# Performance work log

Measured on AMD Instinct MI355X. Metric: run time of the kernel, lower is better.

## Reference

```python
import jax, jax.numpy as jnp
from jax import lax
import numpy as np

D_MODEL = 1024
BATCH = 8
SEQ = 2048
DEPTH = 4

GRID_W = 64
CTX_LEN = 256
N_MOD = 6
MLA_H = 4
MLA_NOPE = 64
MLA_ROPE = 32
MLA_V = 64
MLA_Q_LORA = 256
MLA_KV_LORA = 128
Q_BLOCK = 128
ROPE_THETA = 10000.0
NA_H = 4
NA_D = 64
NA_W = NA_H * NA_D
NA_ROWS = 8
NA_COLS = 16
DN_H = 4
DN_D = 128
DN_W = DN_H * DN_D
DN_CONV = 5
DN_CHUNK = 64
DN_PROJ = 4 * DN_W + 4 * DN_H
IN_W = MLA_Q_LORA + MLA_KV_LORA + MLA_ROPE + 3 * NA_W + DN_PROJ
MIX_W = MLA_H * MLA_V + NA_W + DN_W
FFN_HIDDEN = -(-8 * D_MODEL // (3 * 256)) * 256
EPS = 1e-6


def rms_norm(x, g):
    xf = x.astype(jnp.float32)
    y = xf * lax.rsqrt(jnp.mean(xf * xf, axis=-1, keepdims=True) + EPS)
    return (y * g.astype(jnp.float32)).astype(x.dtype)


def l2_norm(x):
    xf = x.astype(jnp.float32)
    return xf * lax.rsqrt(jnp.sum(xf * xf, axis=-1, keepdims=True) + EPS)


def modulate(h, shift, scale):
    return h * (1 + scale) + shift


def split_in(p):
    sizes = [MLA_Q_LORA, MLA_KV_LORA, MLA_ROPE, NA_W, NA_W, NA_W, DN_PROJ]
    offs = [int(o) for o in np.cumsum(sizes)[:-1]]
    return jnp.split(p, offs, axis=-1)


def axial_rope_tables(n_tok):
    t = jnp.arange(n_tok)
    pos = jnp.stack([t // GRID_W, t % GRID_W], axis=-1).astype(jnp.float32)
    n_freq = MLA_ROPE // 4
    inv = jnp.power(ROPE_THETA, -jnp.arange(n_freq, dtype=jnp.float32) / n_freq)
    ang = pos[:, :, None] * inv
    return jnp.cos(ang), jnp.sin(ang)


def apply_axial_rope(x, cos, sin):
    B, T, H, R = x.shape
    xa = x.astype(jnp.float32).reshape(B, T, H, 2, 2, R // 4)
    x1, x2 = xa[..., 0, :], xa[..., 1, :]
    c, s = cos[None, :, None], sin[None, :, None]
    y = jnp.stack([x1 * c - x2 * s, x1 * s + x2 * c], axis=-2)
    return y.reshape(B, T, H, R).astype(x.dtype)


def softmax_attention(q, k, v, scale):
    s = jnp.einsum('bqhd,bkhd->bhqk', q, k).astype(jnp.float32) * scale
    p = jax.nn.softmax(s, axis=-1).astype(v.dtype)
    return jnp.einsum('bhqk,bkhd->bqhd', p, v)


def blocked_attention(q, k, v, scale):
    B, T, H, d = q.shape
    nb = T // Q_BLOCK
    qb = q.reshape(B, nb, Q_BLOCK, H, d).transpose(1, 0, 2, 3, 4)
    out = lax.map(lambda blk: softmax_attention(blk, k, v, scale), qb)
    return out.transpose(1, 0, 2, 3, 4).reshape(B, T, H, v.shape[-1])


def mla_mixer(q_c, kv_c, k_pe, cq_c, ckv_c, ck_pe, g_q, g_kv, w_q_up, w_kv_up, cos, sin, need_ctx):
    B, T, _ = q_c.shape
    scale = (MLA_NOPE + MLA_ROPE) ** -0.5

    def q_heads(qc):
        return (rms_norm(qc, g_q) @ w_q_up).reshape(qc.shape[0], qc.shape[1], MLA_H, MLA_NOPE + MLA_ROPE)

    def kv_heads(kvc, pe):
        kv = (rms_norm(kvc, g_kv) @ w_kv_up).reshape(kvc.shape[0], kvc.shape[1], MLA_H, MLA_NOPE + MLA_V)
        pe = jnp.broadcast_to(pe, kv.shape[:3] + (MLA_ROPE,))
        return jnp.concatenate([kv[..., :MLA_NOPE], pe], axis=-1), kv[..., MLA_NOPE:]

    q = q_heads(q_c)
    q = jnp.concatenate([q[..., :MLA_NOPE], apply_axial_rope(q[..., MLA_NOPE:], cos, sin)], axis=-1)
    k, v = kv_heads(kv_c, apply_axial_rope(k_pe[:, :, None, :], cos, sin))
    ck, cv = kv_heads(ckv_c, ck_pe[:, :, None, :])
    keys = jnp.concatenate([ck, k], axis=1)
    vals = jnp.concatenate([cv, v], axis=1)
    out = blocked_attention(q, keys, vals, scale).reshape(B, T, MLA_H * MLA_V)
    if not need_ctx:
        return out, None
    cq = q_heads(cq_c)
    c_out = softmax_attention(cq, ck, cv, scale).reshape(cq.shape[0], cq.shape[1], MLA_H * MLA_V)
    return out, c_out


def na_mixer(q, k, v, cq, ck, cv, rel_bias, need_ctx):
    B, T, _ = q.shape
    rows = T // GRID_W
    kh = min(NA_ROWS, rows)
    heads = lambda t: t.reshape(t.shape[0], t.shape[1], NA_H, NA_D)
    q, k, v, cq, ck, cv = heads(q), heads(k), heads(v), heads(cq), heads(ck), heads(cv)
    grid = lambda t: t.reshape(B, rows, GRID_W, NA_H, NA_D)
    qg, kg, vg = grid(q), grid(k), grid(v)
    r = jnp.arange(rows)
    row_idx = jnp.clip(r - kh // 2, 0, rows - kh)[:, None] + jnp.arange(kh)[None, :]
    kb, vb = kg[:, row_idx], vg[:, row_idx]
    col = jnp.arange(GRID_W)
    col_start = jnp.clip(col - NA_COLS // 2, 0, GRID_W - NA_COLS)
    col_ok = (col[None, :] >= col_start[:, None]) & (col[None, :] < col_start[:, None] + NA_COLS)
    dr_i = row_idx - r[:, None] + NA_ROWS - 1
    dc_i = jnp.clip(col[None, :] - col[:, None] + NA_COLS - 1, 0, 2 * NA_COLS - 2)
    bias = rel_bias[:, dr_i[:, None, :, None], dc_i[None, :, None, :]].astype(jnp.float32)
    scale = NA_D ** -0.5
    s_loc = jnp.einsum('brqhd,brjkhd->bhrqjk', qg, kb).astype(jnp.float32) * scale + bias
    s_loc = jnp.where(col_ok[:, None, :], s_loc, -jnp.inf).reshape(B, NA_H, rows, GRID_W, kh * GRID_W)
    s_ctx = jnp.einsum('brqhd,bchd->bhrqc', qg, ck).astype(jnp.float32) * scale
    p = jax.nn.softmax(jnp.concatenate([s_loc, s_ctx], axis=-1), axis=-1).astype(v.dtype)
    p_loc = p[..., :kh * GRID_W].reshape(B, NA_H, rows, GRID_W, kh, GRID_W)
    p_ctx = p[..., kh * GRID_W:]
    o = (jnp.einsum('bhrqjk,brjkhd->brqhd', p_loc, vb)
         + jnp.einsum('bhrqc,bchd->brqhd', p_ctx, cv)).reshape(B, T, NA_W)
    if not need_ctx:
        return o, None
    c_out = softmax_attention(cq, ck, cv, scale).reshape(cq.shape[0], cq.shape[1], NA_W)
    return o, c_out


def centred_depthwise_conv(x, w):
    K = w.shape[0]
    return lax.conv_general_dilated(x, w[:, None, :], window_strides=(1,), padding=[(K // 2, K // 2)],
                                    dimension_numbers=('NWC', 'WIO', 'NWC'), feature_group_count=x.shape[-1])


def chunk_gated_delta_rule(q, k, v, g, beta, state, with_out):
    f32 = jnp.float32
    B, T, H, dk = q.shape
    dv = v.shape[-1]
    N = T // DN_CHUNK

    def blocks(t):
        t = t.astype(f32).reshape((B, N, DN_CHUNK, H) + t.shape[3:])
        return jnp.moveaxis(t, 3, 1)

    q = blocks(q) * dk ** -0.5
    k, v, g, beta = blocks(k), blocks(v), blocks(g), blocks(beta)
    gc = jnp.cumsum(g, axis=-1)
    idx = jnp.arange(DN_CHUNK)
    lower = idx[:, None] >= idx[None, :]
    strict = idx[:, None] > idx[None, :]
    decay = jnp.exp(jnp.where(lower, gc[..., :, None] - gc[..., None, :], -jnp.inf))
    kb = k * beta[..., None]
    L = jnp.where(strict, jnp.einsum('bhnid,bhnjd->bhnij', kb, k) * decay, 0.0)
    eye = jnp.eye(DN_CHUNK, dtype=f32)
    tinv = lax.linalg.triangular_solve(L + eye, jnp.broadcast_to(eye, L.shape), left_side=True,
                                       lower=True, unit_diagonal=True)
    u = tinv @ (v * beta[..., None])
    w = tinv @ (kb * jnp.exp(gc)[..., None])
    k_tail = k * jnp.exp(gc[..., -1:] - gc)[..., None]
    g_last = jnp.exp(gc[..., -1])
    mv = lambda t: jnp.moveaxis(t, 2, 0)
    xs = (mv(u), mv(w), mv(k_tail), mv(g_last))
    if with_out:
        q_dec = q * jnp.exp(gc)[..., None]
        a_intra = jnp.einsum('bhnid,bhnjd->bhnij', q, k) * decay
        xs = xs + (mv(q_dec), mv(a_intra))

    def step(S, xn):
        v_new = xn[0] - xn[1] @ S
        S_new = S * xn[3][..., None, None] + jnp.swapaxes(xn[2], -1, -2) @ v_new
        if with_out:
            return S_new, xn[4] @ S + xn[5] @ v_new
        return S_new, None

    S, o = lax.scan(step, state.astype(f32), xs)
    if with_out:
        o = o.transpose(1, 0, 3, 2, 4).reshape(B, T, H, dv)
    return o, S


def gated_deltanet_mixer(p, pc, conv_w, a_log, dt_bias, g_out, need_ctx):
    def prep(t):
        B, T, _ = t.shape
        qkv = jax.nn.silu(centred_depthwise_conv(t[..., :3 * DN_W], conv_w))
        q, k, v = [s.reshape(B, T, DN_H, DN_D) for s in jnp.split(qkv, 3, axis=-1)]
        a = t[..., 4 * DN_W:4 * DN_W + 2 * DN_H].reshape(B, T, 2, DN_H).astype(jnp.float32)
        b = t[..., 4 * DN_W + 2 * DN_H:].reshape(B, T, 2, DN_H).astype(jnp.float32)
        g = -jnp.exp(a_log.astype(jnp.float32)) * jax.nn.softplus(a + dt_bias.astype(jnp.float32))
        return l2_norm(q), l2_norm(k), v, g, jax.nn.sigmoid(b)

    def direction(seq, d):
        q, k, v, g, beta = seq
        f = (lambda t: jnp.flip(t, axis=1)) if d == 1 else (lambda t: t)
        return f(q), f(k), f(v), f(g[:, :, d]), f(beta[:, :, d])

    lat, cseq = prep(p), prep(pc)
    B = p.shape[0]
    o_lat, o_ctx = 0.0, 0.0
    for d in range(2):
        s0 = jnp.zeros((B, DN_H, DN_D, DN_D), jnp.float32)
        oc, s_ctx = chunk_gated_delta_rule(*direction(cseq, d), s0, need_ctx)
        ol, _ = chunk_gated_delta_rule(*direction(lat, d), s_ctx, True)
        o_lat = o_lat + (jnp.flip(ol, axis=1) if d == 1 else ol)
        if need_ctx:
            o_ctx = o_ctx + (jnp.flip(oc, axis=1) if d == 1 else oc)

    def out_gate(o, t):
        z = t[..., 3 * DN_W:4 * DN_W].reshape(o.shape).astype(jnp.float32)
        return (rms_norm(o, g_out) * jax.nn.silu(z)).reshape(o.shape[0], o.shape[1], DN_W).astype(t.dtype)

    return out_gate(o_lat, p), (out_gate(o_ctx, pc) if need_ctx else None)


def swiglu(h, w_gate, w_up, w_down):
    return (jax.nn.silu(h @ w_gate) * (h @ w_up)) @ w_down


def setup_inputs(seed: int = 0) -> dict:
    key = jax.random.key(seed)
    ks = jax.random.split(key, 24)
    nrm = lambda k, shape, s: jax.random.normal(k, shape, jnp.float32) * s
    gain = lambda k, shape: 1.0 + 0.1 * jax.random.normal(k, shape, jnp.float32)
    dt = jnp.exp(jax.random.uniform(ks[15], (DEPTH, 2, DN_H), jnp.float32, np.log(1e-3), np.log(1e-1)))
    return {
        "x": nrm(ks[0], (BATCH, SEQ, D_MODEL), 1.0),
        "c": nrm(ks[1], (BATCH, D_MODEL), 1.0),
        "ctx": nrm(ks[2], (BATCH, CTX_LEN, D_MODEL), 1.0),
        "c_ctx": nrm(ks[3], (D_MODEL,), 1.0),
        "w_ada": nrm(ks[4], (DEPTH, D_MODEL, N_MOD * D_MODEL), 0.5 * D_MODEL ** -0.5),
        "b_ada": nrm(ks[5], (DEPTH, N_MOD * D_MODEL), 0.01),
        "g_mix": gain(ks[6], (DEPTH, D_MODEL)),
        "w_in": nrm(ks[7], (DEPTH, D_MODEL, IN_W), D_MODEL ** -0.5),
# ... rest of the reference not shown
```

## Files before the change

kernel.hip:

```cpp
#include <hip/hip_runtime.h>
#include <hip/hip_bf16.h>
#include <hip/hip_cooperative_groups.h>
#include <cstdio>
namespace cg = cooperative_groups;

#define DEVI __device__ __forceinline__
typedef unsigned short bf16_t;
typedef short bf16x8 __attribute__((ext_vector_type(8)));
typedef float f32x16 __attribute__((ext_vector_type(16)));

constexpr int M_LAT = 16384, M_CTX = 2048, M_ALL = 18432;
constexpr int DM = 1024, INW = 3248, INWP = 3328, FFN = 2816;
constexpr int C_MQ = 0, C_MKV = 256, C_MPE = 384, C_NQ = 416, C_NK = 672, C_NV = 928, C_DN = 1184;
constexpr int C_DZ = C_DN + 1536, C_DA = C_DN + 2048;

constexpr size_t OFF_WIN = 0;
constexpr size_t OFF_WOUT = OFF_WIN + (size_t)INWP * 1024 * 2;
constexpr size_t OFF_WGU = OFF_WOUT + (size_t)1024 * 1024 * 2;
constexpr size_t OFF_WDN = OFF_WGU + (size_t)2 * FFN * 1024 * 2;
constexpr size_t OFF_WQUP = OFF_WDN + (size_t)1024 * FFN * 2;
constexpr size_t OFF_WKVUP = OFF_WQUP + (size_t)384 * 256 * 2;
constexpr size_t OFF_MOD = OFF_WKVUP + (size_t)512 * 128 * 2;
constexpr size_t OFF_ROPE = OFF_MOD + (size_t)4 * 9 * 6144 * 4;
constexpr size_t OFF_X = OFF_ROPE + (size_t)2048 * 16 * 2 * 4;
// ... 432 lines not shown
#pragma unroll
      for (int nt = 0; nt < 2; ++nt)
#pragma unroll
        for (int r = 0; r < 16; ++r) {
          const int rl = wm * 64 + 4 * (lane >> 5) + mt * 32 + (r & 3) + 8 * (r >> 2);
          const int cl = wn * 64 + nt * 32 + ci;
          const float v = acc[mt][nt][r];
          sO[rl * 136 + cl] = f2bf(v);
          const int col = n0 + cl;
          if (col >= C_DA && col < C_DA + 16) AB[(size_t)(m0 + rl) * 16 + col - C_DA] = v;
        }
    __syncthreads();
#pragma unroll
    for (int e = 0; e < 8; ++e) {
      const int c = tid + 256 * e, rl = c >> 4, ch = c & 15;
      *(uint4*)(P + (size_t)(m0 + rl) * INWP + n0 + ch * 8) = *(const uint4*)(sO + rl * 136 + ch * 8);
    }
    bf16_t* NVT = (bf16_t*)(p.ws + OFF_NVT);
#pragma unroll
    for (int mt = 0; mt < 2; ++mt)
#pragma unroll
      for (int nt = 0; nt < 2; ++nt) {
        const int base = cbase + nt * 32;
        if (base >= C_NV && base < C_NV + 256) {
          const int hv = (base - C_NV) >> 6, dv = ((base - C_NV) & 63) + ci;
#pragma unroll
          for (int g = 0; g < 4; ++g) {
            const int row0 = rbase + mt * 32 + 8 * g;
            int bb, key0;
            if (row0 < M_LAT) { bb = row0 >> 11; key0 = 256 + (row0 & 2047); }
            else { bb = (row0 - M_LAT) >> 8; key0 = (row0 - M_LAT) & 255; }
            uint2 u;
            u.x = pack2(acc[mt][nt][4 * g + 0], acc[mt][nt][4 * g + 1]);
            u.y = pack2(acc[mt][nt][4 * g + 2], acc[mt][nt][4 * g + 3]);
            *(uint2*)(NVT + ((size_t)(bb * 4 + hv) * 64 + dv) * 2304 + key0) = u;
          }
        }
      }
  } else if (EPI == EPI_QUP) {
    bf16_t* QH = (bf16_t*)(p.ws + OFF_QH);
    const float* rc = (const float*)(p.ws + OFF_ROPE);
    const float* rsn = rc + 2048 * 16;
#pragma unroll
    for (int mt = 0; mt < 2; ++mt)
#pragma unroll
      for (int nt = 0; nt < 2; ++nt) {
        const int base = cbase + nt * 32;
        const bool rope = ((base % 96) == 64) && (m0 < M_LAT);
#pragma unroll
        for (int r = 0; r < 16; ++r) {
          int row = rbase + mt * 32 + (r & 3) + 8 * (r >> 2);
          float v = acc[mt][nt][r] * rsv[row - m0];
          float o = __shfl_xor(v, 8);
          if (rope) {
            int t = row & 2047;
            int a = ci >> 4, hf = (ci >> 3) & 1, j = ci & 7;
            float c = rc[t * 16 + a * 8 + j], s = rsn[t * 16 + a * 8 + j];
            v = hf ? (o * s + v * c) : (v * c - o * s);
          }
          QH[(size_t)row * 384 + base + ci] = f2bf(v);
        }
      }
  } else if (EPI == EPI_KVUP) {
    bf16_t* KA = (bf16_t*)(p.ws + OFF_KH);
    bf16_t* VT = (bf16_t*)(p.ws + OFF_VH);
#pragma unroll
    for (int mt = 0; mt < 2; ++mt)
#pragma unroll
      for (int nt = 0; nt < 2; ++nt) {
        const int base = cbase + nt * 32;
        const int h = base >> 7, cc = (base & 127) + ci;
#pragma unroll
        for (int g = 0; g < 4; ++g) {
          const int row0 = rbase + mt * 32 + 8 * g;
          int bb, key0;
          if (row0 < M_LAT) { bb = row0 >> 11; key0 = 256 + (row0 & 2047); }
          else { bb = (row0 - M_LAT) >> 8; key0 = (row0 - M_LAT) & 255; }
          float v0 = acc[mt][nt][4 * g + 0] * rsv[row0 - m0 + 0];
          float v1 = acc[mt][nt][4 * g + 1] * rsv[row0 - m0 + 1];
          float v2 = acc[mt][nt][4 * g + 2] * rsv[row0 - m0 + 2];
          float v3 = acc[mt][nt][4 * g + 3] * rsv[row0 - m0 + 3];
          if (cc < 64) {
            bf16_t* kp = KA + ((size_t)(bb * 4 + h) * 2304 + key0) * 96 + cc;
            kp[0] = f2bf(v0); kp[96] = f2bf(v1); kp[192] = f2bf(v2); kp[288] = f2bf(v3);
          } else {
            uint2 u;
            u.x = pack2(v0, v1);
            u.y = pack2(v2, v3);
            *(uint2*)(VT + ((size_t)(bb * 4 + h) * 64 + (cc - 64)) * 2304 + key0) = u;
          }
        }
      }
  } else if (EPI == EPI_RES) {
    float* X = (float*)(p.ws + OFF_X);
    const float* Xsrc = (l == 0 && gate_i == 2) ? (m0 < M_LAT ? p.x : p.ctx - (size_t)M_LAT * 1024) : X;
    const float* modl = (const float*)(p.ws + OFF_MOD) + (size_t)l * 9 * 6144 + gate_i * 1024;
#pragma unroll
    for (int mt = 0; mt < 2; ++mt)
#pragma unroll
      for (int nt = 0; nt < 2; ++nt)
#pragma unroll
        for (int r = 0; r < 16; ++r) {
          int row = rbase + mt * 32 + (r & 3) + 8 * (r >> 2);
          int col = cbase + nt * 32 + ci;
          int b = row < M_LAT ? (row >> 11) : 8;
          float g = modl[b * 6144 + col];
          size_t idx = (size_t)row * 1024 + col;
          X[idx] = Xsrc[idx] + g * acc[mt][nt][r];
        }
  } else if (EPI == EPI_GU) {
    bf16_t* ACT = (bf16_t*)(p.ws + OFF_P);
    bf16_t* sO = (bf16_t*)smem;
#pragma unroll
    for (int mt = 0; mt < 2; ++mt)
#pragma unroll
      for (int r = 0; r < 16; ++r) {
        const int rl = wm * 64 + 4 * (lane >> 5) + mt * 32 + (r & 3) + 8 * (r >> 2);
        float gt = acc[mt][0][r], up = acc[mt][1][r];
        float a = silu_f(gt) * up;
        sO[rl * 72 + wn * 32 + ci] = f2bf(a);
      }
    __syncthreads();
#pragma unroll
    for (int e = 0; e < 4; ++e) {
      const int c = tid + 256 * e, rl = c >> 3, ch = c & 7;
      *(uint4*)(ACT + (size_t)(m0 + rl) * FFN + (n0 >> 1) + ch * 8) = *(const uint4*)(sO + rl * 72 + ch * 8);
    }
  }
}

template <int EPI>
__device__ void gemm_wide(const Params& p, int l, const bf16_t* __restrict__ A, int lda,
                          const bf16_t* __restrict__ BT, int K, int m0, int n0, int gate_i, char* smem) {
  bf16_t* sA = (bf16_t*)smem;
  bf16_t* sB = sA + 128 * 72;
  const int tid = otid(), lane = tid & 63, w = tid >> 6, wm = w >> 1, wn = w & 1;
  const int lr = tid >> 3, lc = (tid & 7) * 8;
  const bf16_t* Ap = A + (size_t)(m0 + lr) * lda + lc;
  const bf16_t* Bp = BT + (size_t)(n0 + lr) * K + lc;
  uint4 ra0, ra1, ra2, ra3, rb0, rb1, rb2, rb3, rb4, rb5, rb6, rb7;
#define LOAD_AB()                                   \
  ra0 = *(const uint4*)(Ap);                        \
  ra1 = *(const uint4*)(Ap + (size_t)32 * lda);     \
  ra2 = *(const uint4*)(Ap + (size_t)64 * lda);     \
  ra3 = *(const uint4*)(Ap + (size_t)96 * lda);     \
  rb0 = *(const uint4*)(Bp);                        \
  rb1 = *(const uint4*)(Bp + (size_t)32 * K);       \
  rb2 = *(const uint4*)(Bp + (size_t)64 * K);       \
  rb3 = *(const uint4*)(Bp + (size_t)96 * K);       \
  rb4 = *(const uint4*)(Bp + (size_t)128 * K);      \
  rb5 = *(const uint4*)(Bp + (size_t)160 * K);      \
  rb6 = *(const uint4*)(Bp + (size_t)192 * K);      \
  rb7 = *(const uint4*)(Bp + (size_t)224 * K);
  LOAD_AB()
  f32x16 acc[2][4];
#pragma unroll
  for (int i = 0; i < 2; ++i)
#pragma unroll
    for (int j = 0; j < 4; ++j)
#pragma unroll
      for (int r = 0; r < 16; ++r) acc[i][j][r] = 0.f;
  const int nk = K / 64;
  for (int kt = 0; kt < nk; ++kt) {
    __syncthreads();
    *(uint4*)(sA + (lr + 0) * 72 + lc) = ra0;
    *(uint4*)(sA + (lr + 32) * 72 + lc) = ra1;
    *(uint4*)(sA + (lr + 64) * 72 + lc) = ra2;
    *(uint4*)(sA + (lr + 96) * 72 + lc) = ra3;
    *(uint4*)(sB + (lr + 0) * 72 + lc) = rb0;
    *(uint4*)(sB + (lr + 32) * 72 + lc) = rb1;
    *(uint4*)(sB + (lr + 64) * 72 + lc) = rb2;
    *(uint4*)(sB + (lr + 96) * 72 + lc) = rb3;
    *(uint4*)(sB + (lr + 128) * 72 + lc) = rb4;
    *(uint4*)(sB + (lr + 160) * 72 + lc) = rb5;
    *(uint4*)(sB + (lr + 192) * 72 + lc) = rb6;
    *(uint4*)(sB + (lr + 224) * 72 + lc) = rb7;
    __syncthreads();
    if (kt + 1 < nk) {
      Ap += 64;
      Bp += 64;
      LOAD_AB()
    }
    __builtin_amdgcn_sched_barrier(0);
#pragma unroll
    for (int ks = 0; ks < 4; ++ks) {
      const int ko = ks * 16 + (lane >> 5) * 8;
      bf16x8 a0 = *(const bf16x8*)(sA + (wm * 64 + (lane & 31)) * 72 + ko);
      bf16x8 a1 = *(const bf16x8*)(sA + (wm * 64 + 32 + (lane & 31)) * 72 + ko);
#pragma unroll
      for (int nt = 0; nt < 4; ++nt) {
        bf16x8 b = *(const bf16x8*)(sB + (wn * 128 + nt * 32 + (lane & 31)) * 72 + ko);
        acc[0][nt] = __builtin_amdgcn_mfma_f32_32x32x16_bf16(a0, b, acc[0][nt], 0, 0, 0);
        acc[1][nt] = __builtin_amdgcn_mfma_f32_32x32x16_bf16(a1, b, acc[1][nt], 0, 0, 0);
      }
    }
  }
#undef LOAD_AB
  const int ci = lane & 31;
  const int rbase = m0 + wm * 64 + 4 * (lane >> 5);
  const int cbase = n0 + wn * 128;
  if (EPI == EPI_P) {
    bf16_t* P = (bf16_t*)(p.ws + OFF_P);
    float* AB = (float*)(p.ws + OFF_AB);
    bf16_t* NVT = (bf16_t*)(p.ws + OFF_NVT);
#pragma unroll
    for (int mt = 0; mt < 2; ++mt)
#pragma unroll
      for (int nt = 0; nt < 4; ++nt) {
        const int base = cbase + nt * 32;
#pragma unroll
        for (int r = 0; r < 16; ++r) {
          int row = rbase + mt * 32 + (r & 3) + 8 * (r >> 2);
          int col = base + ci;
          float v = acc[mt][nt][r];
          P[(size_t)row * INWP + col] = f2bf(v);
          if (col >= C_DA && col < C_DA + 16) AB[(size_t)row * 16 + col - C_DA] = v;
        }
        if (base >= C_NV && base < C_NV + 256) {
          const int hv = (base - C_NV) >> 6, dv = ((base - C_NV) & 63) + ci;
#pragma unroll
          for (int g = 0; g < 4; ++g) {
            const int row0 = rbase + mt * 32 + 8 * g;
            int bb, key0;
            if (row0 < M_LAT) { bb = row0 >> 11; key0 = 256 + (row0 & 2047); }
            else { bb = (row0 - M_LAT) >> 8; key0 = (row0 - M_LAT) & 255; }
            uint2 u;
            u.x = pack2(acc[mt][nt][4 * g + 0], acc[mt][nt][4 * g + 1]);
            u.y = pack2(acc[mt][nt][4 * g + 2], acc[mt][nt][4 * g + 3]);
            *(uint2*)(NVT + ((size_t)(bb * 4 + hv) * 64 + dv) * 2304 + key0) = u;
          }
        }
      }
  } else if (EPI == EPI_GU) {
    bf16_t* ACT = (bf16_t*)(p.ws + OFF_P);
#pragma unroll
    for (int mt = 0; mt < 2; ++mt)
#pragma unroll
      for (int pr = 0; pr < 2; ++pr)
#pragma unroll
        for (int r = 0; r < 16; ++r) {
          int row = rbase + mt * 32 + (r & 3) + 8 * (r >> 2);
          float gt = acc[mt][2 * pr][r], up = acc[mt][2 * pr + 1][r];
          float a = silu_f(gt) * up;
          ACT[(size_t)row * FFN + ((cbase >> 6) + pr) * 32 + ci] = f2bf(a);
        }
  }
}

__device__ void kpe_item(const Params& p, int it) {
  const int tid = otid();
  const bf16_t* P = (const bf16_t*)(p.ws + OFF_P);
  bf16_t* KH = (bf16_t*)(p.ws + OFF_KH);
  const float* rc = (const float*)(p.ws + OFF_ROPE);
  const float* rsn = rc + 2048 * 16;
  const int row = it * 8 + (tid >> 5), i = tid & 31;
  float v = bf2f(P[(size_t)row * INWP + C_MPE + i]);
  float o = __shfl_xor(v, 8);
  if (row < M_LAT) {
    int t = row & 2047;
    int a = i >> 4, hf = (i >> 3) & 1, j = i & 7;
    float c = rc[t * 16 + a * 8 + j], s = rsn[t * 16 + a * 8 + j];
    v = hf ? (o * s + v * c) : (v * c - o * s);
  }
  bf16_t bv = f2bf(v);
  int bb, key;
  if (row < M_LAT) { bb = row >> 11; key = 256 + (row & 2047); }
  else { bb = (row - M_LAT) >> 8; key = (row - M_LAT) & 255; }
#pragma unroll
  for (int h = 0; h < 4; ++h) KH[((size_t)(bb * 4 + h) * 2304 + key) * 96 + 64 + i] = bv;
}

__device__ void dn_prep(const Params& p, int l, int it, char* smem) {
  float* buf = (float*)smem;
  float* nrm = buf + 8 * 1536;
  const int tid = otid();
  const bf16_t* P = (const bf16_t*)(p.ws + OFF_P);
  bf16_t* DQ = (bf16_t*)(p.ws + OFF_DNQKV);
  const int r0 = it * 8;
  int seq_lo, seq_hi;
  if (r0 < M_LAT) {
    seq_lo = (r0 >> 11) << 11;
    seq_hi = seq_lo + 2048;
  } else {
    int rr = r0 - M_LAT;
    seq_lo = M_LAT + ((rr >> 8) << 8);
    seq_hi = seq_lo + 256;
  }
  const float* cw = p.conv_w + (size_t)l * 5 * 1536;
  __syncthreads();
  for (int c6 = 0; c6 < 6; ++c6) {
    const int ch = c6 * 256 + tid;
    float w0 = cw[ch], w1 = cw[1536 + ch], w2 = cw[2 * 1536 + ch], w3 = cw[3 * 1536 + ch], w4 = cw[4 * 1536 + ch];
    float xw[12];
#pragma unroll
    for (int j = 0; j < 12; ++j) {
      int r = r0 - 2 + j;
      xw[j] = (r >= seq_lo && r < seq_hi) ? bf2f(P[(size_t)r * INWP + C_DN + ch]) : 0.f;
    }
#pragma unroll
    for (int j = 0; j < 8; ++j) {
      float y = w0 * xw[j] + w1 * xw[j + 1] + w2 * xw[j + 2] + w3 * xw[j + 3] + w4 * xw[j + 4];
      buf[j * 1536 + ch] = silu_f(y);
    }
  }
  __syncthreads();
  {
    int vec = tid >> 2, part = tid & 3;
    int rr = vec >> 3, hv = vec & 7;
    const float* v = buf + rr * 1536 + hv * 128 + part * 32;
    float ss = 0.f;
#pragma unroll
    for (int i = 0; i < 32; ++i) ss += v[i] * v[i];
    ss += __shfl_xor(ss, 1);
    ss += __shfl_xor(ss, 2);
    if (part == 0) nrm[vec] = rsqrtf(ss + 1e-6f);
  }
  __syncthreads();
  for (int i = tid; i < 8 * 1536; i += 256) {
    int rr = i / 1536, ch = i - rr * 1536;
    float v = buf[i];
    if (ch < 1024) v *= nrm[rr * 8 + (ch >> 7)];
    DQ[(size_t)(r0 + rr) * 1536 + ch] = f2bf(v);
  }
}


DEVI int rowmap(int r, int hh) { return (r & 3) + 8 * (r >> 2) + 4 * hh; }

DEVI void unpack8(const uint4& u, float* f) {
  f[0] = bflo(u.x); f[1] = bfhi(u.x); f[2] = bflo(u.y); f[3] = bfhi(u.y);
  f[4] = bflo(u.z); f[5] = bfhi(u.z); f[6] = bflo(u.w); f[7] = bfhi(u.w);
}
__device__ void dn_chunk_prep(const Params& p, int l, int item, char* smem) {
  float* sW = (float*)smem;
  bf16_t* sKb = (bf16_t*)(smem + 7680);
  float* sL0 = (float*)(smem + 25088);
  float* sL1 = sL0 + 64 * 68;
  float* sg = (float*)(smem + 59904);
  float* sbt = sg + 128;
  const int tid = otid(), lane = tid & 63, w = tid >> 6, li = lane & 31, hh = lane >> 5;
  const int chunk = item >> 2, h = item & 3;
  int row0, seq_lo, seq_hi;
  if (chunk < 256) {
    int b = chunk >> 5;
    row0 = b * 2048 + (chunk & 31) * 64; seq_lo = b * 2048; seq_hi = seq_lo + 2048;
  } else {
    int cc = chunk - 256, b = cc >> 2;
    row0 = M_LAT + b * 256 + (cc & 3) * 64; seq_lo = M_LAT + b * 256; seq_hi = seq_lo + 256;
  }
// ... 820 lines not shown
    }
    if (tid < 32) {
      int row = dn_rowof(s0 + tid, b, d);
      float a = AB[(size_t)row * 16 + d * 4 + h];
      float bb = AB[(size_t)row * 16 + 8 + d * 4 + h];
      float xx = a + dtb;
      const float ee = __expf(xx);
    float sp = ee < 0.25f ? ee * (1.f - ee * (0.5f - ee * (0.33333333f - ee * (0.25f - 0.2f * ee))))
                          : (xx > 20.f ? xx : __logf(1.f + ee));
      gs[tid] = __expf(Aneg * sp);
      bs[tid] = 1.f / (1.f + __expf(-bb));
    }
    __syncthreads();
    for (int tk = 0; tk < 32; ++tk) {
      const float eg = gs[tk], beta = bs[tk];
      const float vv = vs[tk * 64 + w * 16 + c];
      const float4* k4 = (const float4*)(ks + tk * 128 + kg * 32);
      const float4* q4 = (const float4*)(qs + tk * 128 + kg * 32);
      float part = 0.f;
#pragma unroll
      for (int i = 0; i < 8; ++i) {
        float4 kk = k4[i];
        S[4 * i + 0] *= eg; S[4 * i + 1] *= eg; S[4 * i + 2] *= eg; S[4 * i + 3] *= eg;
        part += kk.x * S[4 * i + 0] + kk.y * S[4 * i + 1] + kk.z * S[4 * i + 2] + kk.w * S[4 * i + 3];
      }
      part += __shfl_xor(part, 16);
      part += __shfl_xor(part, 32);
      const float delta = beta * (vv - part);
      float po = 0.f;
#pragma unroll
      for (int i = 0; i < 8; ++i) {
        float4 kk = k4[i];
        float4 qq = q4[i];
        S[4 * i + 0] += kk.x * delta; S[4 * i + 1] += kk.y * delta; S[4 * i + 2] += kk.z * delta; S[4 * i + 3] += kk.w * delta;
        po += qq.x * S[4 * i + 0] + qq.y * S[4 * i + 1] + qq.z * S[4 * i + 2] + qq.w * S[4 * i + 3];
      }
      po += __shfl_xor(po, 16);
      po += __shfl_xor(po, 32);
      if (kg == 0) {
        int row = dn_rowof(s0 + tk, b, d);
        float o = po * 0.08838834764831845f;
        if (d == 0)
          MIX[(size_t)row * 1024 + 512 + h * 128 + col] = f2bf(o);
        else
          OB[(size_t)row * 512 + h * 128 + col] = f2bf(o);
      }
    }
  }
}

__device__ void phaseD(const Params& p, int l, char* smem) {
  const int nb = gridDim.x, bid = blockIdx.x;
  if (bid < 64) {
    dn_scan(p, l, bid, smem);
    return;
  }
  const int nb2 = nb - 64;
  const int n_early = l < 3 ? N_CONV_EARLY : 0;
  for (int it = bid - 64; it < 1152 + N_CONV_LATE + n_early; it += nb2) {
    if (it < 576) {
      int item = it;
      if (it < 512) item = ((it & 7) * 64) + (it >> 3);
      else if (l == 3) continue;
      mla_flash(p, item, smem);
    } else if (it < 1152) {
      if (l == 3 && it - 576 >= 512) continue;
      na_flash(p, l, it - 576, smem);
    } else if (it < 1152 + N_CONV_LATE) {
      conv_item_late(p, l, it - 1152, (float*)smem);
    } else {
      conv_item_early(p, l + 1, it - 1152 - N_CONV_LATE, (float*)smem);
    }
  }
}

__device__ void outgate_item(const Params& p, int l, int item) {
  const int w = otid() >> 6, lane = otid() & 63;
  const int row = item * 4 + w;
  const bf16_t* P = (const bf16_t*)(p.ws + OFF_P);
  bf16_t* MIX = (bf16_t*)(p.ws + OFF_HM);
  const int h = lane >> 4, cb = (lane & 15) * 8;
  uint4 uo = *(const uint4*)(MIX + (size_t)row * 1024 + 512 + h * 128 + cb);
  uint4 ub = *(const uint4*)(P + (size_t)row * INWP + C_DN + h * 128 + cb);
  uint4 uz = *(const uint4*)(P + (size_t)row * INWP + C_DZ + h * 128 + cb);
  float o[8], z[8];
  o[0] = bflo(uo.x) + bflo(ub.x); o[1] = bfhi(uo.x) + bfhi(ub.x); o[2] = bflo(uo.y) + bflo(ub.y); o[3] = bfhi(uo.y) + bfhi(ub.y);
  o[4] = bflo(uo.z) + bflo(ub.z); o[5] = bfhi(uo.z) + bfhi(ub.z); o[6] = bflo(uo.w) + bflo(ub.w); o[7] = bfhi(uo.w) + bfhi(ub.w);
  z[0] = bflo(uz.x); z[1] = bfhi(uz.x); z[2] = bflo(uz.y); z[3] = bfhi(uz.y);
  z[4] = bflo(uz.z); z[5] = bfhi(uz.z); z[6] = bflo(uz.w); z[7] = bfhi(uz.w);
  float ss = 0.f;
#pragma unroll
  for (int e = 0; e < 8; ++e) ss += o[e] * o[e];
  ss += __shfl_xor(ss, 1);
  ss += __shfl_xor(ss, 2);
  ss += __shfl_xor(ss, 4);
  ss += __shfl_xor(ss, 8);
  const float r = rsqrtf(ss * (1.f / 128.f) + 1e-6f);
  const float* go = p.g_out + l * 128 + cb;
  float y[8];
#pragma unroll
  for (int e = 0; e < 8; ++e) y[e] = o[e] * r * go[e] * silu_f(z[e]);
  uint4 u;
  u.x = pack2(y[0], y[1]); u.y = pack2(y[2], y[3]); u.z = pack2(y[4], y[5]); u.w = pack2(y[6], y[7]);
  *(uint4*)(MIX + (size_t)row * 1024 + 512 + h * 128 + cb) = u;
}

__device__ void final_item(const Params& p, int item) {
  const int w = otid() >> 6, lane = otid() & 63;
  const int row = item * 4 + w;
  const float4* xr = (const float4*)((const float*)(p.ws + OFF_X) + (size_t)row * 1024);
  float4 v[4];
  float ss = 0.f;
#pragma unroll
  for (int i = 0; i < 4; ++i) {
    v[i] = xr[lane + 64 * i];
    ss += v[i].x * v[i].x + v[i].y * v[i].y + v[i].z * v[i].z + v[i].w * v[i].w;
  }
  ss = wave_sum(ss);
  const float r = rsqrtf(ss * (1.f / 1024.f) + 1e-6f);
  const float4* g4 = (const float4*)p.g_final;
  float4* o4 = (float4*)(p.out + (size_t)row * 1024);
#pragma unroll
  for (int i = 0; i < 4; ++i) {
    float4 gg = g4[lane + 64 * i];
    float4 y;
    y.x = v[i].x * r * gg.x; y.y = v[i].y * r * gg.y; y.z = v[i].z * r * gg.z; y.w = v[i].w * r * gg.w;
    o4[lane + 64 * i] = y;
  }
}

constexpr int N_PHASES = 1 + 9 * 4 + 1;

__global__ void __launch_bounds__(256, 2) mega(Params p) {
  __shared__ __attribute__((aligned(16))) char smem[SMEM_BYTES];
  cg::grid_group grid = cg::this_grid();
  const int nb = gridDim.x, bid = blockIdx.x;
  __shared__ uint4 xb_words;
  if (threadIdx.x == 0) xb_words = make_uint4(0u, 0u, 0u, 0u);
  __syncthreads();
  XcdBarrier xb = xcd_barrier_post((unsigned*)(p.ws + OFF_BAR), (volatile LAS unsigned*)&xb_words);
#ifdef PROBE_S
  bool again = false;
#endif
  for (int ph = p.ph_lo; ph < p.ph_hi; ++ph) {
    if (ph == 0) {
      phase0(p, smem);
    } else if (ph == N_PHASES - 1) {
      for (int it = bid; it < M_LAT / 4; it += nb) final_item(p, it);
    } else {
      const int l = (ph - 1) / 9, s = (ph - 1) % 9;
      if (s == 0) {
        phaseA(p, l, smem);
      } else if (s == 1) {
        for (int it = bid; it < 144 * 26; it += nb) {
          int mt, nt;
          tile_map(it, 26, mt, nt);
          gemm_tile<EPI_P>(p, l, (const bf16_t*)(p.ws + OFF_HM), 1024, (const bf16_t*)(p.ws + OFF_WIN), 1024,
                           mt * 128, nt * 128, 0, smem);
        }
      } else if (s == 2) {
        phaseC(p, l, smem);
      } else if (s == 3) {
        phaseD(p, l, smem);
      } else if (s == 4) {
        for (int it = bid; it < (l == 3 ? M_LAT : M_ALL) / 4; it += nb) outgate_item(p, l, it);
      } else if (s == 5) {
        const int mpx = l == 3 ? 16 : 18;
        for (int it = bid; it < 8 * mpx * 8; it += nb) {
          int mt, nt;
          tile_map(it, 8, mt, nt, mpx);
          gemm_tile<EPI_RES>(p, l, (const bf16_t*)(p.ws + OFF_HM), 1024, (const bf16_t*)(p.ws + OFF_WOUT), 1024,
                             mt * 128, nt * 128, 2, smem);
        }
      } else if (s == 6) {
        for (int it = bid; it < (l == 3 ? M_LAT : M_ALL) / 4; it += nb)
          norm_rows(p, false, (bf16_t*)(p.ws + OFF_HM), p.g_ffn + l * 1024,
                    (const float*)(p.ws + OFF_MOD) + (size_t)l * 9 * 6144, 3, 4, it);
      } else if (s == 7) {
        const int mpx = l == 3 ? 16 : 18;
        for (int it = bid; it < 8 * mpx * 44; it += nb) {
          int mt, nt;
          tile_map(it, 44, mt, nt, mpx);
          gemm_tile<EPI_GU>(p, l, (const bf16_t*)(p.ws + OFF_HM), 1024, (const bf16_t*)(p.ws + OFF_WGU), 1024,
                            mt * 128, nt * 128, 0, smem);
        }
      } else {
        const int mpx = l == 3 ? 16 : 18;
        for (int it = bid; it < 8 * mpx * 8; it += nb) {
          int mt, nt;
          tile_map(it, 8, mt, nt, mpx);
          gemm_tile<EPI_RES>(p, l, (const bf16_t*)(p.ws + OFF_P), FFN, (const bf16_t*)(p.ws + OFF_WDN), FFN,
                             mt * 128, nt * 128, 5, smem);
        }
      }
    }
#ifdef PROBE_S
    {
      const bool hit = (PROBE_S == 9) ? (ph == 0) : (ph != 0 && ph != N_PHASES - 1 && ((ph - 1) % 9) == PROBE_S);
      if (hit && !again) {
        again = true;
        if (p.use_cg) grid.sync(); else xcd_barrier(xb);
        --ph;
        continue;
      }
      again = false;
    }
#endif
    if (ph + 1 < p.ph_hi) {
      if (p.use_cg) grid.sync();
      else xcd_barrier(xb);
    }
  }
}

extern "C" void kernel_launch(void* const* d_in, const int* in_sizes, int n_in, void* d_out, int out_size, void* d_ws,
                              size_t ws_size, hipStream_t stream) {
  static int grid_blocks = 0;
  if (!grid_blocks) {
    int dev = 0, cus = 0, per_cu = 0;
    hipGetDevice(&dev);
    hipDeviceGetAttribute(&cus, hipDeviceAttributeMultiprocessorCount, dev);
    hipOccupancyMaxActiveBlocksPerMultiprocessor(&per_cu, mega, 256, 0);
    if (per_cu < 1) per_cu = 1;
    if (per_cu > 2) per_cu = 2;
    grid_blocks = cus * per_cu;
  }
  Params p{};
  const float** pp = (const float**)&p;
  for (int i = 0; i < 23; ++i) pp[i] = (const float*)d_in[i];
  p.out = (float*)d_out;
  p.ws = (char*)d_ws;
  p.ph_lo = 0;
  p.ph_hi = N_PHASES;
  p.use_cg = 0;
  p.pad0 = 0;
  hipMemsetAsync((char*)d_ws + OFF_BAR, 0, XCD_BAR_WORDS * sizeof(unsigned), stream);
  void* args[] = {&p};
  hipError_t e = hipLaunchCooperativeKernel((void*)mega, dim3(grid_blocks), dim3(256), args, 0, stream);
  if (e != hipSuccess) {
    fprintf(stderr, "cooperative launch failed: %s (grid %d)\n", hipGetErrorString(e), grid_blocks);
    (void)hipGetLastError();
    for (int ph = 0; ph < N_PHASES; ++ph) {
      p.ph_lo = ph;
      p.ph_hi = ph + 1;
      hipLaunchKernelGGL(mega, dim3(grid_blocks), dim3(256), 0, stream, p);
    }
  }
}
```

Measured before the change: 5.247 ms.

## Use 128x256 wide GEMM tiles for input and gate/up projections with batched LDS fragment loads

The input-projection and SwiGLU gate/up GEMM phases now call a wide-tile routine covering 128x256 outputs per work item, which halves the tile count and doubles B-operand reuse per A load. The wide GEMM's inner loop is reworked so each half-step loads all A/B fragments from LDS first, then issues 16 MFMAs under raised wave priority, separated by scheduling barriers. An extra barrier is added before the first global loads. The wider tiles increase register pressure and reduce the number of parallel work items, which may hurt load balance across the grid.

Measured after the change: 5.208 ms. About the same (-0.7%).

```diff
diff --git a/kernel.hip b/kernel.hip
--- a/kernel.hip
+++ b/kernel.hip
@@ -608,6 +608,7 @@
   rb5 = *(const uint4*)(Bp + (size_t)160 * K);      \
   rb6 = *(const uint4*)(Bp + (size_t)192 * K);      \
   rb7 = *(const uint4*)(Bp + (size_t)224 * K);
+  __syncthreads();
   LOAD_AB()
   f32x16 acc[2][4];
 #pragma unroll
@@ -617,6 +618,32 @@
 #pragma unroll
       for (int r = 0; r < 16; ++r) acc[i][j][r] = 0.f;
   const int nk = K / 64;
+  const bf16_t* pa = sA + (wm * 64 + (lane & 31)) * 72 + (lane >> 5) * 8;
+  const bf16_t* pb = sB + (wn * 128 + (lane & 31)) * 72 + (lane >> 5) * 8;
+#define MM8(A0, A1, B0, B1, B2, B3)                                                   \
+  acc[0][0] = __builtin_amdgcn_mfma_f32_32x32x16_bf16(A0, B0, acc[0][0], 0, 0, 0);    \
+  acc[1][0] = __builtin_amdgcn_mfma_f32_32x32x16_bf16(A1, B0, acc[1][0], 0, 0, 0);    \
+  acc[0][1] = __builtin_amdgcn_mfma_f32_32x32x16_bf16(A0, B1, acc[0][1], 0, 0, 0);    \
+  acc[1][1] = __builtin_amdgcn_mfma_f32_32x32x16_bf16(A1, B1, acc[1][1], 0, 0, 0);    \
+  acc[0][2] = __builtin_amdgcn_mfma_f32_32x32x16_bf16(A0, B2, acc[0][2], 0, 0, 0);    \
+  acc[1][2] = __builtin_amdgcn_mfma_f32_32x32x16_bf16(A1, B2, acc[1][2], 0, 0, 0);    \
+  acc[0][3] = __builtin_amdgcn_mfma_f32_32x32x16_bf16(A0, B3, acc[0][3], 0, 0, 0);    \
+  acc[1][3] = __builtin_amdgcn_mfma_f32_32x32x16_bf16(A1, B3, acc[1][3], 0, 0, 0);
+#define HALF_STEP(KO)                                                                                   \
+  {                                                                                                     \
+    bf16x8 fa00 = *(const bf16x8*)(pa + (KO)), fa01 = *(const bf16x8*)(pa + 32 * 72 + (KO));            \
+    bf16x8 fb00 = *(const bf16x8*)(pb + (KO)), fb01 = *(const bf16x8*)(pb + 32 * 72 + (KO));            \
+    bf16x8 fb02 = *(const bf16x8*)(pb + 64 * 72 + (KO)), fb03 = *(const bf16x8*)(pb + 96 * 72 + (KO));  \
+    bf16x8 fa10 = *(const bf16x8*)(pa + (KO) + 16), fa11 = *(const bf16x8*)(pa + 32 * 72 + (KO) + 16);  \
+    bf16x8 fb10 = *(const bf16x8*)(pb + (KO) + 16), fb11 = *(const bf16x8*)(pb + 32 * 72 + (KO) + 16);  \
+    bf16x8 fb12 = *(const bf16x8*)(pb + 64 * 72 + (KO) + 16), fb13 = *(const bf16x8*)(pb + 96 * 72 + (KO) + 16); \
+    __builtin_amdgcn_sched_barrier(0);                                                                  \
+    __builtin_amdgcn_s_setprio(1);                                                                      \
+    MM8(fa00, fa01, fb00, fb01, fb02, fb03)                                                             \
+    MM8(fa10, fa11, fb10, fb11, fb12, fb13)                                                             \
+    __builtin_amdgcn_s_setprio(0);                                                                      \
+    __builtin_amdgcn_sched_barrier(0);                                                                  \
+  }
   for (int kt = 0; kt < nk; ++kt) {
     __syncthreads();
     *(uint4*)(sA + (lr + 0) * 72 + lc) = ra0;
@@ -638,19 +665,11 @@
       LOAD_AB()
     }
     __builtin_amdgcn_sched_barrier(0);
-#pragma unroll
-    for (int ks = 0; ks < 4; ++ks) {
-      const int ko = ks * 16 + (lane >> 5) * 8;
-      bf16x8 a0 = *(const bf16x8*)(sA + (wm * 64 + (lane & 31)) * 72 + ko);
-      bf16x8 a1 = *(const bf16x8*)(sA + (wm * 64 + 32 + (lane & 31)) * 72 + ko);
-#pragma unroll
-      for (int nt = 0; nt < 4; ++nt) {
-        bf16x8 b = *(const bf16x8*)(sB + (wn * 128 + nt * 32 + (lane & 31)) * 72 + ko);
-        acc[0][nt] = __builtin_amdgcn_mfma_f32_32x32x16_bf16(a0, b, acc[0][nt], 0, 0, 0);
-        acc[1][nt] = __builtin_amdgcn_mfma_f32_32x32x16_bf16(a1, b, acc[1][nt], 0, 0, 0);
-      }
-    }
-  }
+    HALF_STEP(0)
+    HALF_STEP(32)
+  }
+#undef HALF_STEP
+#undef MM8
 #undef LOAD_AB
   const int ci = lane & 31;
   const int rbase = m0 + wm * 64 + 4 * (lane >> 5);
@@ -1777,11 +1796,11 @@
       if (s == 0) {
         phaseA(p, l, smem);
       } else if (s == 1) {
-        for (int it = bid; it < 144 * 26; it += nb) {
+        for (int it = bid; it < 144 * 13; it += nb) {
           int mt, nt;
-          tile_map(it, 26, mt, nt);
-          gemm_tile<EPI_P>(p, l, (const bf16_t*)(p.ws + OFF_HM), 1024, (const bf16_t*)(p.ws + OFF_WIN), 1024,
-                           mt * 128, nt * 128, 0, smem);
+          tile_map(it, 13, mt, nt);
+          gemm_wide<EPI_P>(p, l, (const bf16_t*)(p.ws + OFF_HM), 1024, (const bf16_t*)(p.ws + OFF_WIN), 1024,
+                           mt * 128, nt * 256, 0, smem);
         }
       } else if (s == 2) {
         phaseC(p, l, smem);
@@ -1803,11 +1822,11 @@
                     (const float*)(p.ws + OFF_MOD) + (size_t)l * 9 * 6144, 3, 4, it);
       } else if (s == 7) {
         const int mpx = l == 3 ? 16 : 18;
-        for (int it = bid; it < 8 * mpx * 44; it += nb) {
+        for (int it = bid; it < 8 * mpx * 22; it += nb) {
           int mt, nt;
-          tile_map(it, 44, mt, nt, mpx);
-          gemm_tile<EPI_GU>(p, l, (const bf16_t*)(p.ws + OFF_HM), 1024, (const bf16_t*)(p.ws + OFF_WGU), 1024,
-                            mt * 128, nt * 128, 0, smem);
+          tile_map(it, 22, mt, nt, mpx);
+          gemm_wide<EPI_GU>(p, l, (const bf16_t*)(p.ws + OFF_HM), 1024, (const bf16_t*)(p.ws + OFF_WGU), 1024,
+                            mt * 128, nt * 256, 0, smem);
         }
       } else {
         const int mpx = l == 3 ? 16 : 18;
```
